# Kernel tuning notes

Hardware: AMD Instinct MI355X
Metric: run time of the kernel (lower is better)

The kernel has to match this reference:

```python
"""Hybrid bidirectional encoder layer with parallel head groups (Hymba-style).

One combined input projection feeds three token-mixer head groups that all read the
same RMS-normalised input:
  A: grouped-query attention, per-head RMS-normalised q/k, 2-D axial rotary positions
     over the token grid, dense bidirectional, swept in 128-query blocks;
  B: LongNet-style dilated sliding-window attention, 3 head groups with (window, dilation)
     = (128,1), (512,4), (2048,16), keys gathered by stride, T5 relative-position bias,
     group outputs weighted by their softmax denominators;
  M: cross-attention into 256 memory tokens.
Each group output is RMS-normalised, concatenated, and sent through one output
projection; sandwich RMSNorm around the mixer and around a squared-ReLU MLP.

Inputs:  x_prompt (BATCH, SEQ, D_MODEL), x_sample (DEC_BATCH, DEC_SEQ, D_MODEL),
         mem_prompt (BATCH, 256, D_MODEL), mem_sample (DEC_BATCH, 256, D_MODEL), weights.
Outputs: (y_prompt (BATCH, SEQ, D_MODEL), y_sample (DEC_BATCH, DEC_SEQ, D_MODEL)).
"""
import math
import jax, jax.numpy as jnp
from jax import lax
import numpy as np


D_MODEL = 2048
BATCH = 4
SEQ = 2048
DEPTH = 1
DEC_BATCH = 16
DEC_SEQ = 2048

HEAD_DIM = 128
N_HEADS_A = 6
N_KV_A = 2
GQA_GROUP = N_HEADS_A // N_KV_A
DIL_PAIRS = ((128, 1), (512, 4), (2048, 16))
N_DIL = len(DIL_PAIRS)
HEADS_PER_DIL = 2
N_HEADS_B = N_DIL * HEADS_PER_DIL
N_HEADS_M = 4
N_MEM = 256
WIDTH_A = N_HEADS_A * HEAD_DIM
WIDTH_B = N_HEADS_B * HEAD_DIM
WIDTH_M = N_HEADS_M * HEAD_DIM
MIX_WIDTH = WIDTH_A + WIDTH_B + WIDTH_M
IN_SIZES = (WIDTH_A, N_KV_A * HEAD_DIM, N_KV_A * HEAD_DIM, WIDTH_B, WIDTH_B, WIDTH_B, WIDTH_M)
IN_COLS = sum(IN_SIZES)
IN_SPLITS = tuple(int(c) for c in np.cumsum(IN_SIZES)[:-1])
D_FF = 4 * D_MODEL
GRID_W = 64
ROPE_THETA = 10000.0
ROPE_AXIS_DIM = HEAD_DIM // 2
ROPE_PAIRS = ROPE_AXIS_DIM // 2
NUM_BUCKETS = 32
MAX_DISTANCE = 1024
Q_BLOCK = 128
EPS = 1e-6
NEG_INF = -1e30
ATTN_SCALE = HEAD_DIM ** -0.5


def rms_norm(x, g):
    xf = x.astype(jnp.float32)
    y = xf * lax.rsqrt(jnp.mean(jnp.square(xf), axis=-1, keepdims=True) + EPS)
    return (y * g.astype(jnp.float32)).astype(x.dtype)


def t5_bucket(rel):
    """Bidirectional T5 bucket of rel = key_pos - query_pos (int32)."""
    nb = NUM_BUCKETS // 2
    max_exact = nb // 2
    base = jnp.where(rel > 0, nb, 0)
    n = jnp.abs(rel)
    nf = jnp.maximum(n, 1).astype(jnp.float32)
    large = max_exact + (jnp.log(nf / max_exact) / math.log(MAX_DISTANCE / max_exact)
                         * (nb - max_exact)).astype(jnp.int32)
    large = jnp.minimum(large, nb - 1)
    return base + jnp.where(n < max_exact, n, large)


def axial_rope_tables(seq_len):
    rows = seq_len // GRID_W
    row = jnp.repeat(jnp.arange(rows), GRID_W).astype(jnp.float32)
    col = jnp.tile(jnp.arange(GRID_W), rows).astype(jnp.float32)
    inv = ROPE_THETA ** (-(2.0 * jnp.arange(ROPE_PAIRS, dtype=jnp.float32)) / ROPE_AXIS_DIM)
    ang_r = (row[:, None] * inv)[:, None, :]
    ang_c = (col[:, None] * inv)[:, None, :]
    return jnp.cos(ang_r), jnp.sin(ang_r), jnp.cos(ang_c), jnp.sin(ang_c)


def _rotate(a, cos, sin):
    a1, a2 = a[..., :ROPE_PAIRS], a[..., ROPE_PAIRS:]
    return jnp.concatenate([a1 * cos - a2 * sin, a2 * cos + a1 * sin], axis=-1)


def apply_axial_rope(x, cos_r, sin_r, cos_c, sin_c):
    xf = x.astype(jnp.float32)
    xr = _rotate(xf[..., :ROPE_AXIS_DIM], cos_r, sin_r)
    xc = _rotate(xf[..., ROPE_AXIS_DIM:], cos_c, sin_c)
    return jnp.concatenate([xr, xc], axis=-1).astype(x.dtype)


def gqa_attention(q, k, v):
    B, S = q.shape[0], q.shape[1]
    nblk = S // Q_BLOCK
    qg = q.reshape(B, nblk, Q_BLOCK, N_KV_A, GQA_GROUP, HEAD_DIM).transpose(1, 0, 2, 3, 4, 5)

    def block(qi):
        s = jnp.einsum("bqkgd,bskd->bkgqs", qi, k).astype(jnp.float32) * ATTN_SCALE
        p = jax.nn.softmax(s, axis=-1).astype(v.dtype)
        return jnp.einsum("bkgqs,bskd->bqkgd", p, v)

    o = lax.map(block, qg)
    return o.transpose(1, 0, 2, 3, 4, 5).reshape(B, S, WIDTH_A)


def dilated_group(q, k, v, bias_tab, window, dil):
    """Bidirectional dilated sliding-window attention for one (window, dilation) group.

    q/k/v: (B, S, H, D). Query t attends to t + j*dil for |j| <= window // (2*dil).
    Positions are gathered by stride into dil residue subsequences, where the pattern is a
    dense band of half-width n_side, evaluated in banded blocks of n_side queries.
    Returns output (B, S, H, D) and log softmax denominator (B, S, H).
    """
    B, S, H, Dh = q.shape
    n_side = window // (2 * dil)
    band = n_side
    L = S // dil
    Lp = -(-L // band) * band
    nb = Lp // band

    def to_sub(x):
        x = x.reshape(B, L, dil, H, Dh).transpose(0, 2, 1, 3, 4)
        return jnp.pad(x, ((0, 0), (0, 0), (0, Lp - L), (0, 0), (0, 0)))

    def to_band(x):
        xp = jnp.pad(x, ((0, 0), (0, 0), (band, band), (0, 0), (0, 0)))
        xp = xp.reshape(B, dil, nb + 2, band, H, Dh)
        return jnp.concatenate([xp[:, :, :-2], xp[:, :, 1:-1], xp[:, :, 2:]], axis=3)

    qs = to_sub(q).reshape(B, dil, nb, band, H, Dh)
    kb = to_band(to_sub(k))
    vb = to_band(to_sub(v))

    i = jnp.arange(band)
    j = jnp.arange(3 * band)
    rel = j[None, :] - band - i[:, None]
    key_m = jnp.arange(nb)[:, None, None] * band - band + j[None, None, :]
    valid = (jnp.abs(rel) <= n_side)[None] & (key_m >= 0) & (key_m < L)
    bias = bias_tab[t5_bucket(rel * dil)].astype(jnp.float32).transpose(2, 0, 1)

    s = jnp.einsum("bcnqhd,bcnkhd->bcnhqk", qs, kb).astype(jnp.float32) * ATTN_SCALE
    s = jnp.where(valid[None, None, :, None], s + bias[None, None, None], NEG_INF)
    lse = jax.nn.logsumexp(s, axis=-1)
    p = jnp.exp(s - lse[..., None]).astype(v.dtype)
    o = jnp.einsum("bcnhqk,bcnkhd->bcnqhd", p, vb)
    o = o.reshape(B, dil, Lp, H, Dh)[:, :, :L].transpose(0, 2, 1, 3, 4).reshape(B, S, H, Dh)
    lse = lse.transpose(0, 1, 2, 4, 3).reshape(B, dil, Lp, H)[:, :, :L]
    lse = lse.transpose(0, 2, 1, 3).reshape(B, S, H)
    return o, lse


def dilated_attention(q, k, v, rel_bias):
    B, S = q.shape[0], q.shape[1]
    shp = (B, S, N_DIL, HEADS_PER_DIL, HEAD_DIM)
    q, k, v = q.reshape(shp), k.reshape(shp), v.reshape(shp)
    tab = rel_bias.reshape(NUM_BUCKETS, N_DIL, HEADS_PER_DIL)
    outs, lses = [], []
    for g, (window, dil) in enumerate(DIL_PAIRS):
        o, lse = dilated_group(q[:, :, g], k[:, :, g], v[:, :, g], tab[:, g], window, dil)
        outs.append(o)
        lses.append(lse)
    alpha = jax.nn.softmax(jnp.stack(lses), axis=0)
    o = alpha[..., None] * jnp.stack(outs).astype(jnp.float32)
    return o.transpose(1, 2, 0, 3, 4).reshape(B, S, WIDTH_B).astype(q.dtype)


def memory_attention(q, mem, mem_norm, w_mem_kv):
    B, S = q.shape[0], q.shape[1]
    q = q.reshape(B, S, N_HEADS_M, HEAD_DIM)
    kv = (rms_norm(mem, mem_norm) @ w_mem_kv).reshape(B, mem.shape[1], 2, N_HEADS_M, HEAD_DIM)
    s = jnp.einsum("bshd,bmhd->bhsm", q, kv[:, :, 0]).astype(jnp.float32) * ATTN_SCALE
    p = jax.nn.softmax(s, axis=-1).astype(q.dtype)
    return jnp.einsum("bhsm,bmhd->bshd", p, kv[:, :, 1]).reshape(B, S, WIDTH_M)


def encoder_layer(x, mem, rel_bias, pre_mix_norm, w_in, q_norm_a, k_norm_a, mem_norm,
                  w_mem_kv, out_norm_a, out_norm_b, out_norm_m, w_out, post_mix_norm,
                  pre_ffn_norm, w_up, w_down, post_ffn_norm):
    B, S, _ = x.shape
    h = rms_norm(x, pre_mix_norm)
    qa, ka, va, qb, kb, vb, qm = jnp.split(h @ w_in, IN_SPLITS, axis=-1)

    cos_r, sin_r, cos_c, sin_c = axial_rope_tables(S)
    qa = apply_axial_rope(rms_norm(qa.reshape(B, S, N_HEADS_A, HEAD_DIM), q_norm_a), cos_r, sin_r, cos_c, sin_c)
    ka = apply_axial_rope(rms_norm(ka.reshape(B, S, N_KV_A, HEAD_DIM), k_norm_a), cos_r, sin_r, cos_c, sin_c)
    o_a = gqa_attention(qa, ka, va.reshape(B, S, N_KV_A, HEAD_DIM))

    o_b = dilated_attention(qb, kb, vb, rel_bias)

    o_m = memory_attention(qm, mem, mem_norm, w_mem_kv)

    mix = jnp.concatenate([rms_norm(o_a, out_norm_a), rms_norm(o_b, out_norm_b),
                           rms_norm(o_m, out_norm_m)], axis=-1)
    x = x + rms_norm(mix @ w_out, post_mix_norm)

    h = rms_norm(x, pre_ffn_norm)
    u = jnp.square(jax.nn.relu(h @ w_up))
    return x + rms_norm(u @ w_down, post_ffn_norm)


def setup_inputs(seed: int = 0) -> dict:
    key = jax.random.key(seed)
    ks = jax.random.split(key, 24)

    def nrm(k, shape, scale):
        return jax.random.normal(k, shape, jnp.float32) * scale

    def gain(k, shape):
        return 1.0 + 0.02 * jax.random.normal(k, shape, jnp.float32)

    return {
        "x_prompt": nrm(ks[0], (BATCH, SEQ, D_MODEL), 1.0),
        "x_sample": nrm(ks[1], (DEC_BATCH, DEC_SEQ, D_MODEL), 1.0),
        "mem_prompt": nrm(ks[2], (BATCH, N_MEM, D_MODEL), 1.0),
        "mem_sample": nrm(ks[3], (DEC_BATCH, N_MEM, D_MODEL), 1.0),
        "rel_bias": nrm(ks[4], (NUM_BUCKETS, N_HEADS_B), 0.5),
        "pre_mix_norm": gain(ks[5], (DEPTH, D_MODEL)),
        "w_in": nrm(ks[6], (DEPTH, D_MODEL, IN_COLS), D_MODEL ** -0.5),
        "q_norm_a": gain(ks[7], (DEPTH, HEAD_DIM)),
        "k_norm_a": gain(ks[8], (DEPTH, HEAD_DIM)),
        "mem_norm": gain(ks[9], (DEPTH, D_MODEL)),
        "w_mem_kv": nrm(ks[10], (DEPTH, D_MODEL, 2 * WIDTH_M), D_MODEL ** -0.5),
        "out_norm_a": gain(ks[11], (DEPTH, WIDTH_A)),
        "out_norm_b": gain(ks[12], (DEPTH, WIDTH_B)),
        "out_norm_m": gain(ks[13], (DEPTH, WIDTH_M)),
        "w_out": nrm(ks[14], (DEPTH, MIX_WIDTH, D_MODEL), MIX_WIDTH ** -0.5),
        "post_mix_norm": gain(ks[15], (DEPTH, D_MODEL)),
        "pre_ffn_norm": gain(ks[16], (DEPTH, D_MODEL)),
        "w_up": nrm(ks[17], (DEPTH, D_MODEL, D_FF), D_MODEL ** -0.5),
        "w_down": nrm(ks[18], (DEPTH, D_FF, D_MODEL), D_FF ** -0.5),
        "post_ffn_norm": gain(ks[19], (DEPTH, D_MODEL)),
    }


def reference(x_prompt, x_sample, mem_prompt, mem_sample, rel_bias, pre_mix_norm, w_in,
              q_norm_a, k_norm_a, mem_norm, w_mem_kv, out_norm_a, out_norm_b, out_norm_m,
              w_out, post_mix_norm, pre_ffn_norm, w_up, w_down, post_ffn_norm):
    def trunk(x, mem):
        for l in range(DEPTH):
            x = encoder_layer(x, mem, rel_bias, pre_mix_norm[l], w_in[l], q_norm_a[l],
                              k_norm_a[l], mem_norm[l], w_mem_kv[l], out_norm_a[l],
                              out_norm_b[l], out_norm_m[l], w_out[l], post_mix_norm[l],
                              pre_ffn_norm[l], w_up[l], w_down[l], post_ffn_norm[l])
        return x

    y_prompt = trunk(x_prompt, mem_prompt)
    y_sample = trunk(x_sample, mem_sample)
    return (y_prompt, y_sample)
```

## Files before the change

### kernel.hip

```cpp
#include <hip/hip_runtime.h>
#include <hip/hip_cooperative_groups.h>
#include <cstdio>
#include <cstdint>
namespace cg = cooperative_groups;
namespace pg8 {
#define PG8_LAS __attribute__((address_space(3)))
typedef unsigned short bf16_t;
typedef short bf16x8 __attribute__((ext_vector_type(8)));
typedef float f32x4 __attribute__((ext_vector_type(4)));
typedef unsigned u32x4 __attribute__((ext_vector_type(4)));
constexpr int BM = 256, BK = 64, HALF = 128, HTB = HALF * BK * 2  , STAGE_BYTES = 8 * HTB, NXCD = 8, WGM = 8;

__host__ __device__ __forceinline__ int lds_byte(int r, int c) { const int st = (r >> 4) * 2 + (c >> 5), rr = r & 15, cc = c & 31, ob = rr * 64 + cc * 2; return st * 1024 + (ob ^ (((ob >> 9) & 1) << 5)); }
__host__ __device__ __forceinline__ void stage_rc(int b, int& R, int& C) { const int st = b / 1024, sb = b % 1024, swz = sb ^ (((sb >> 9) & 1) << 5); R = (st >> 1) * 16 + swz / 64; C = (st & 1) * 32 + (swz % 64) / 2; }
__host__ __device__ __forceinline__ int perm32(int rho) { const int n = rho >> 4, i = rho & 15; return 8 * (i >> 2) + 4 * n + (i & 3); }

struct Unit { int pm, pn; };
struct Gemm { const bf16_t* A; const bf16_t* Bt; int M, N, K; };

struct StaticOrder {
    int nM, nN, nwg, G, c;
    __host__ __device__ void init(int M, int N, int G_, int c_) { nM = M / BM; nN = N / BM; nwg = nM * nN; G = G_; c = c_; }
    __host__ __device__ bool next(int i, Unit& u) const {
        const long L = (long)i * G + c; if (L >= nwg) return false;
        int wgid = (int)L; { const int q = nwg / NXCD, r = nwg % NXCD, xcd = wgid % NXCD, off = wgid / NXCD; wgid = (xcd < r ? xcd * (q + 1) : r * (q + 1) + (xcd - r) * q) + off; }
        const int nig = WGM * nN, gid = wgid / nig, fm = gid * WGM, gsz = (nM - fm) < WGM ? (nM - fm) : WGM;
        u.pm = fm + ((wgid % nig) % gsz); u.pn = (wgid % nig) / gsz; return true;
    }
    __device__ __forceinline__ void a_ready(const Unit&) const {}
    __device__ __forceinline__ void done(const Unit&) const {}
};

__device__ __forceinline__ unsigned cvt_pk_bf16(float lo, float hi) { unsigned r; asm volatile("v_cvt_pk_bf16_f32 %0, %1, %2" : "=v"(r) : "v"(lo), "v"(hi)); return r; }
typedef float f32x2 __attribute__((ext_vector_type(2)));
template <int ACT, bool MEMSPLIT> struct EpiOut {
    static constexpr bool PERM = true, AFTER_DRAIN = false;
    static constexpr int SPLIT_PM = 160, SPLIT_PN = 16;
    bf16_t* O; int ldc; bf16_t* O2; int ldc2;
    __device__ __forceinline__ void operator()(const f32x4 (&acc)[2][2][4][2], const Unit& u, int wr, int wc, int fr, int fq) const {
        int row0 = u.pm * BM + wr * 64 + fr; int colt = u.pn * BM; bf16_t* base = O; int ld = ldc;
        if (MEMSPLIT) { if (u.pm >= SPLIT_PM) { base = O2; ld = ldc2; row0 -= SPLIT_PM * BM; colt -= SPLIT_PN * BM; } }
        const int col0 = colt + wc * 32 + 8 * fq;
#pragma unroll
        for (int ai = 0; ai < 2; ++ai)
#pragma unroll
            for (int m = 0; m < 4; ++m) { bf16_t* rowp = base + (size_t)(row0 + ai * HALF + m * 16) * ld + col0;
#pragma unroll
                for (int bj = 0; bj < 2; ++bj) { f32x4 v0 = acc[ai][bj][m][0], v1 = acc[ai][bj][m][1];
                    if (ACT == 2) {
#pragma unroll
                        for (int e = 0; e < 4; ++e) { const float a = fmaxf(v0[e], 0.f), b = fmaxf(v1[e], 0.f); v0[e] = a * a; v1[e] = b * b; } }
                    u32x4 w; w.x = cvt_pk_bf16(v0[0], v0[1]); w.y = cvt_pk_bf16(v0[2], v0[3]); w.z = cvt_pk_bf16(v1[0], v1[1]); w.w = cvt_pk_bf16(v1[2], v1[3]);
                    *(u32x4*)(rowp + bj * HALF) = w; } }
    }
};
struct OrderWithMem {
    StaticOrder so; int nextra;
    __host__ __device__ bool next(int i, Unit& u) const {
        const long L = (long)i * so.G + so.c; if (L < so.nwg) return so.next(i, u);
        const int e = (int)(L - so.nwg); if (e >= nextra) return false;
        u.pm = 160 + e % 20; u.pn = 16 + e / 20; return true;
    }
    __device__ __forceinline__ void a_ready(const Unit&) const {}
    __device__ __forceinline__ void done(const Unit&) const {}
};

template <class Epi, class Sched, bool ALIGN_EPI = false, bool SP2 = false>
__device__ __forceinline__ void gemm_phase(PG8_LAS unsigned char* lds, const Gemm g, const Sched& S, const Epi& E) {
    const int tid = threadIdx.x, wid = __builtin_amdgcn_readfirstlane(tid >> 6), lane = tid & 63, wr = wid >> 2, wc = wid & 3, fr = lane & 15, fq = lane >> 4;
    const int K = g.K, nt = K / BK;
    unsigned voffA[2], voffB[2];
#pragma unroll
    for (int i = 0; i < 2; ++i) { int R, C; stage_rc(tid * 16 + i * 8192, R, C); const int Rb = Epi::PERM ? ((R & ~31) + perm32(R & 31)) : R;
        voffA[i] = (unsigned)(R * K + C) * 2u; voffB[i] = (unsigned)(Rb * K + C) * 2u; }
    const size_t kstep = (size_t)(BK * 2);
    const size_t hstep = (size_t)HALF * K * 2;
    const size_t tstep = 2 * hstep;
    const unsigned ldsw = (unsigned)wid * 1024u;
    const int aoff = lds_byte(wr * 64 + fr, fq * 8), boff = lds_byte(wc * 32 + fr, fq * 8);
#define PG8_SA(b, h) (((b) * 2 + (h)) * HTB)
#define PG8_SB(b, h) ((4 + (b) * 2 + (h)) * HTB)
#define PG8_STAGE(bufoff, gbase, voff) do { _Pragma("unroll") for (int _i = 0; _i < 2; ++_i) \
        __builtin_amdgcn_global_load_lds((const unsigned*)((const char*)(gbase) + (voff)[_i]), (PG8_LAS unsigned*)(lds + (bufoff) + ldsw + _i * 8192), 16, 0, 0); } while (0)
#define PG8_LDA(dst, b, h) do { _Pragma("unroll") for (int m = 0; m < 4; ++m) _Pragma("unroll") for (int k = 0; k < 2; ++k) dst[m][k] = *(const PG8_LAS bf16x8*)(lds + PG8_SA(b, h) + aoff + m * 2048 + k * 1024); } while (0)
#define PG8_LDB(dst, b, h) do { _Pragma("unroll") for (int n = 0; n < 2; ++n) _Pragma("unroll") for (int k = 0; k < 2; ++k) dst[n][k] = *(const PG8_LAS bf16x8*)(lds + PG8_SB(b, h) + boff + n * 2048 + k * 1024); } while (0)
#define PG8_MMA(ai, bj, At, Bt) do { __builtin_amdgcn_s_setprio(1); _Pragma("unroll") for (int m = 0; m < 4; ++m) _Pragma("unroll") for (int n = 0; n < 2; ++n) _Pragma("unroll") for (int k = 0; k < 2; ++k) \
        acc[ai][bj][m][n] = __builtin_amdgcn_mfma_f32_16x16x32_bf16(Bt[n][k], At[m][k], acc[ai][bj][m][n], 0, 0, 0); __builtin_amdgcn_s_setprio(0); } while (0)
#define PG8_WAIT_V(n) asm volatile("s_waitcnt vmcnt(" #n ")" ::: "memory")
#define PG8_WAIT_L(n) asm volatile("s_waitcnt lgkmcnt(" #n ")" ::: "memory")
#define PG8_BAR __builtin_amdgcn_s_barrier()
#define PG8_SCHED __builtin_amdgcn_sched_barrier(0)
    Unit cur, nxt; int ui = 0;
    if (!S.next(0, cur)) return;
    f32x4 acc[2][2][4][2];
#pragma unroll
    for (int a = 0; a < 2; ++a)
#pragma unroll
        for (int b = 0; b < 2; ++b)
#pragma unroll
            for (int m = 0; m < 4; ++m)
#pragma unroll
                for (int n = 0; n < 2; ++n) acc[a][b][m][n] = (f32x4){0.f, 0.f, 0.f, 0.f};
    bf16x8 At[4][2], B0[2][2], B1[2][2];
    const char* cA = (const char*)g.A + (size_t)cur.pm * tstep; const char* cB = (const char*)g.Bt + (size_t)cur.pn * tstep;
    S.a_ready(cur);
    if constexpr (SP2) {
        PG8_STAGE(PG8_SB(0, 0), cB, voffB); PG8_STAGE(PG8_SB(0, 1), cB + hstep, voffB); PG8_STAGE(PG8_SA(0, 0), cA, voffA); PG8_STAGE(PG8_SA(0, 1), cA + hstep, voffA);
        if (wr == 1) PG8_BAR;
        PG8_WAIT_V(2); PG8_BAR;
        PG8_STAGE(PG8_SB(1, 0), cB + kstep, voffB); PG8_STAGE(PG8_SA(1, 0), cA + kstep, voffA); PG8_STAGE(PG8_SB(1, 1), cB + hstep + kstep, voffB);
        PG8_WAIT_V(6); PG8_BAR;
    } else {
        PG8_STAGE(PG8_SB(0, 0), cB, voffB); PG8_STAGE(PG8_SA(0, 0), cA, voffA); PG8_STAGE(PG8_SB(0, 1), cB + hstep, voffB); PG8_STAGE(PG8_SA(0, 1), cA + hstep, voffA);
        if (wr == 1) PG8_BAR;
        PG8_WAIT_V(4); PG8_BAR;
        PG8_STAGE(PG8_SB(1, 0), cB + kstep, voffB); PG8_STAGE(PG8_SA(1, 0), cA + kstep, voffA); PG8_STAGE(PG8_SB(1, 1), cB + hstep + kstep, voffB);
        PG8_WAIT_V(6); PG8_BAR;
    }
    for (;;) {
        const bool has_next = S.next(ui + 1, nxt);
        const char* nA = has_next ? (const char*)g.A + (size_t)nxt.pm * tstep : cA; const char* nB = has_next ? (const char*)g.Bt + (size_t)nxt.pn * tstep : cB;
        for (int t = 0; t < nt; t += 2) {
            const bool last = (t == nt - 2);
            const char* a1 = cA + (size_t)(t + 1) * kstep;
            const char* a2 = last ? nA : cA + (size_t)(t + 2) * kstep; const char* b2 = last ? nB : cB + (size_t)(t + 2) * kstep;
            const char* a3 = a2 + kstep; const char* b3 = b2 + kstep;
            if (last && has_next) S.a_ready(nxt);
            if constexpr (SP2) {
            PG8_LDB(B0, 0, 0); PG8_LDB(B1, 0, 1); PG8_SCHED; PG8_LDA(At, 0, 0); PG8_STAGE(PG8_SA(1, 1), a1 + hstep, voffA);
            PG8_WAIT_V(8); PG8_WAIT_L(0); PG8_BAR; PG8_MMA(0, 0, At, B0); PG8_MMA(0, 1, At, B1); PG8_BAR; PG8_SCHED;
            PG8_LDA(At, 0, 1); PG8_STAGE(PG8_SB(0, 0), b2, voffB); PG8_STAGE(PG8_SB(0, 1), b2 + hstep, voffB); PG8_STAGE(PG8_SA(0, 0), a2, voffA);
            PG8_WAIT_V(8); PG8_WAIT_L(0); PG8_BAR; PG8_MMA(1, 0, At, B0); PG8_MMA(1, 1, At, B1); PG8_BAR; PG8_SCHED;
            PG8_LDB(B0, 1, 0); PG8_LDB(B1, 1, 1); PG8_SCHED; PG8_LDA(At, 1, 0); PG8_STAGE(PG8_SA(0, 1), a2 + hstep, voffA);
            PG8_WAIT_V(8); PG8_WAIT_L(0); PG8_BAR; PG8_MMA(0, 0, At, B0); PG8_MMA(0, 1, At, B1); PG8_BAR; PG8_SCHED;
            PG8_LDA(At, 1, 1); PG8_STAGE(PG8_SB(1, 0), b3, voffB); PG8_STAGE(PG8_SB(1, 1), b3 + hstep, voffB); PG8_STAGE(PG8_SA(1, 0), a3, voffA);
            PG8_WAIT_V(8); PG8_WAIT_L(0); PG8_BAR; PG8_MMA(1, 0, At, B0); PG8_MMA(1, 1, At, B1); PG8_BAR; PG8_SCHED;
            } else {
            PG8_LDB(B0, 0, 0); PG8_SCHED; PG8_LDA(At, 0, 0); PG8_STAGE(PG8_SA(1, 1), a1 + hstep, voffA);
            PG8_WAIT_L(8); PG8_BAR; PG8_WAIT_L(0); PG8_MMA(0, 0, At, B0); PG8_BAR; PG8_SCHED;
            PG8_LDB(B1, 0, 1); PG8_STAGE(PG8_SB(0, 0), b2, voffB);
            PG8_BAR; PG8_WAIT_L(0); PG8_MMA(0, 1, At, B1); PG8_BAR;
            PG8_LDA(At, 0, 1); PG8_STAGE(PG8_SA(0, 0), a2, voffA);
// ... 199 lines not shown
  for (int r = 0; r < 16; ++r) { const int qo = wid * QBLK + crow(r, hi);
    long ot = qo; if (MODE == 1) ot = two ? ((qo & 127) * dil + (qo >> 7)) : qo * dil;
    bf16* Ow = Oh + ot * LDO + r32;
#pragma unroll
    for (int d0 = 0; d0 < 4; ++d0) Ow[d0 * 32] = f2bf(o[d0][r] * rli[r]); }
  if (MODE == 1) { if (hi == 0) lse_o[(long)qt * 6] = m_reg * SCALE + logf(l_reg); }
#undef KTOK0
#undef KPOS0
#undef SLOAD
#undef SWRITE
#undef SWAIT
#undef RESC
#undef MASK
}

__device__ __forceinline__ void attn_unit_band(const bf16* __restrict__ Qh, const bf16* __restrict__ Kh, const bf16* __restrict__ Vh, bf16* __restrict__ Oh,
                                               float* __restrict__ lse_o, const int ldk, const int NT, const int dil, const int two, const int m0, const int ms,
                                               const float* __restrict__ bias_g, char* lds) {
  constexpr int LDQ = 4096, LDO = 2048;
  const int tid = threadIdx.x, wid = tid >> 6, lane = tid & 63, r32 = lane & 31, hi = lane >> 5;
  bf16* V_lds = (bf16*)lds; bf16* K_lds = (bf16*)(lds + 2 * SHM_V);
  float* ws = (float*)(lds + 2 * SHM_V + 2 * SHM_K) + wid * 64; float* li_l = ws; float* al_l = ws + 32;
  float* biasL = (float*)(lds + 2 * SHM_V + 2 * SHM_K + NW * 64 * 4);
  float m_reg = MINIT, l_reg = 0; f32x16 o[4] = {}; bf16x8 qr[8];
  const int qi = wid * QBLK + r32;
  const int qt = two ? ((qi & 127) * dil + (qi >> 7)) : qi * dil, qpos = two ? ((qi & 127) + 4096 * (qi >> 7)) : (m0 + qi);
  const bf16* Qw = Qh + (long)qt * LDQ + hi * 8;
#pragma unroll
  for (int d0 = 0; d0 < 8; ++d0) qr[d0] = *reinterpret_cast<const bf16x8*>(Qw + d0 * 16);
  if (tid < 129) {
    const int rel = (tid - 64) * dil, n = rel < 0 ? -rel : rel; const float nf = (float)(n > 1 ? n : 1);
    int large = 8 + (int)(logf(nf * 0.125f) / 4.852030263919617f * 8.0f); large = large < 15 ? large : 15;
    const int bucket = (rel > 0 ? 16 : 0) + (n < 8 ? n : large);
    biasL[tid] = bias_g[bucket * 6] * (1.0f / SCALE);
  }
  const int sr = tid >> 4, sc = (tid & 15) * 8, vst0 = v_st(sr, sc), vst1 = v_st(32 + sr, sc);
  const int vb0 = (int)(uintptr_t)V_lds + v_rd_base(lane);
  const unsigned lo0 = (unsigned)(sr * dil * ldk + sc), lo1 = lo0 + (unsigned)(32 * dil * ldk);
  bf16x8 vs0, vs1, ks0, ks1;
#define KTOK0(j) (two ? ((64 * ((j) & 1)) * dil + ((j) >> 1)) : (ms + 64 * (j)) * dil)
#define KPOS0(j) (two ? (64 * ((j) & 1) + 4096 * ((j) >> 1)) : (ms + 64 * (j)))
#define SLOAD(j) do { const long tb_ = (long)__builtin_amdgcn_readfirstlane(KTOK0(j)) * ldk; const bf16* kt_ = Kh + tb_; const bf16* vt_ = Vh + tb_; \
    vs0 = *reinterpret_cast<const bf16x8*>(vt_ + lo0); vs1 = *reinterpret_cast<const bf16x8*>(vt_ + lo1); \
    ks0 = *reinterpret_cast<const bf16x8*>(kt_ + lo0); ks1 = *reinterpret_cast<const bf16x8*>(kt_ + lo1); } while (0)
  SLOAD(0);
  for (int j = 0; j < NT; ++j) {
    asm volatile("s_waitcnt vmcnt(0)" ::: "memory");
    __syncthreads();
    *(bf16x8*)((char*)V_lds + vst0) = vs0; *(bf16x8*)((char*)V_lds + vst1) = vs1;
    *(bf16x8*)((char*)K_lds + KSWZ(sr, sc * 2)) = ks0; *(bf16x8*)((char*)K_lds + KSWZ(32 + sr, sc * 2)) = ks1;
    __syncthreads();
    if (j + 1 < NT) SLOAD(j + 1);
    f32x16 p0, p1; float mn, al; bf16x8 pa0, pa1, pa2, pa3;
    SBAR(); qkt(p0, p1, K_lds, qr, r32, hi);
    band_mask(p0, p1, KPOS0(j) - qpos + 64, hi, biasL);
    partialSM(p0, p1, m_reg, mn, al);
    if (__any(al < 1.f)) { if (hi == 0) al_l[r32] = al; asm volatile("s_waitcnt lgkmcnt(0)" ::: "memory");
#pragma unroll
      for (int d = 0; d < 4; ++d)
#pragma unroll
        for (int r = 0; r < 16; ++r) o[d][r] *= al_l[crow(r, hi)]; }
    finishSM(p0, p1, al, l_reg, pa0, pa1, pa2, pa3); SBAR();
    pv_d0(o, vb0, pa0, pa1, pa2, pa3);
  }
  if (hi == 0) li_l[r32] = l_reg; asm volatile("s_waitcnt lgkmcnt(0)" ::: "memory");
  float rli[16];
#pragma unroll
  for (int r = 0; r < 16; ++r) rli[r] = __builtin_amdgcn_rcpf(li_l[crow(r, hi)]);
#pragma unroll
  for (int r = 0; r < 16; ++r) { const int qo = wid * QBLK + crow(r, hi);
    const long ot = two ? ((qo & 127) * dil + (qo >> 7)) : qo * dil;
    bf16* Ow = Oh + ot * LDO + r32;
#pragma unroll
    for (int d0 = 0; d0 < 4; ++d0) Ow[d0 * 32] = f2bf(o[d0][r] * rli[r]); }
  if (hi == 0) lse_o[(long)qt * 6] = m_reg * SCALE + logf(l_reg);
#undef KTOK0
#undef KPOS0
#undef SLOAD
}
#undef KSWZ
#undef SBAR
}
#define LAS __attribute__((address_space(3)))
typedef unsigned short bf16;
typedef float f32x4 __attribute__((ext_vector_type(4)));
typedef unsigned u32x4 __attribute__((ext_vector_type(4)));
typedef float f32x2 __attribute__((ext_vector_type(2)));

constexpr int NWAVES = 8;
constexpr int DM = 2048, SEQ = 2048, NB_P = 4, NB_S = 16, NBATCH = NB_P + NB_S;
constexpr int TOK_P = NB_P * SEQ, TOK = NBATCH * SEQ;
constexpr int NMEM = 256, MEMROWS = NBATCH * NMEM;
constexpr int INC = 4096, DFF = 8192, MEMKV = 1024;
constexpr int C_QA = 0, C_KA = 768, C_VA = 1024, C_QB = 1280, C_KB = 2048, C_VB = 2816, C_QM = 3584;
constexpr float EPS = 1e-6f;

constexpr size_t MiB = 1u << 20;
constexpr size_t WS_ROPE = 1 * MiB;
constexpr size_t WS_WIN = 2 * MiB, WS_WMEM = 18 * MiB;
constexpr size_t WS_WOUT = 22 * MiB, WS_WUP = 30 * MiB, WS_WDOWN = 62 * MiB;
constexpr size_t WS_LSE = 94 * MiB;
constexpr size_t WS_KVM = 96 * MiB;
constexpr size_t WS_H = 112 * MiB, WS_MEMN = 272 * MiB;
constexpr size_t WS_U = 296 * MiB;
constexpr size_t WS_END = WS_U + (size_t)TOK * DFF * 2;
static_assert(WS_WMEM == WS_WIN + (size_t)INC * DM * 2 && WS_MEMN == WS_H + (size_t)TOK * DM * 2, "contiguous operands");
static_assert(WS_LSE + (size_t)TOK * 6 * 4 <= WS_KVM && WS_KVM + (size_t)MEMROWS * MEMKV * 2 <= WS_H && WS_MEMN + (size_t)MEMROWS * DM * 2 <= WS_U, "ws map");

constexpr int RING_BYTES = 131072;
constexpr int LDS_BYTES = 147456;
static_assert(att::SHM_ATTN <= RING_BYTES && pg8::STAGE_BYTES <= RING_BYTES, "LDS map");

__device__ __forceinline__ float wave_sum(float v) {
#pragma unroll
    for (int o = 1; o < 64; o <<= 1) v += __shfl_xor(v, o);
    return v;
}
__device__ __forceinline__ unsigned f2bf(float f) { unsigned u = __builtin_bit_cast(unsigned, f); return (u + 0x7fffu + ((u >> 16) & 1u)) >> 16; }
__device__ __forceinline__ unsigned pk2(float lo, float hi) { return f2bf(lo) | (f2bf(hi) << 16); }
__device__ __forceinline__ float bflo(unsigned w) { return __uint_as_float(w << 16); }
__device__ __forceinline__ float bfhi(unsigned w) { return __uint_as_float(w & 0xffff0000u); }
__device__ __forceinline__ u32x4 pack8(const f32x4 a, const f32x4 b) { u32x4 o; o.x = pk2(a.x, a.y); o.y = pk2(a.z, a.w); o.z = pk2(b.x, b.y); o.w = pk2(b.z, b.w); return o; }
__device__ __forceinline__ void unpack8(const u32x4 w, f32x4& a, f32x4& b) { a = (f32x4){bflo(w.x), bfhi(w.x), bflo(w.y), bfhi(w.y)}; b = (f32x4){bflo(w.z), bfhi(w.z), bflo(w.w), bfhi(w.w)}; }
__device__ __forceinline__ float sumsq4(const f32x4 a) { return (a.x * a.x + a.y * a.y) + (a.z * a.z + a.w * a.w); }

__device__ __forceinline__ void p0_transpose_item(const float* __restrict__ W, int K, int N, bf16* __restrict__ WT, LAS float* scr, int item, int lane) {
    const int nblk = N / 32, kb = item / nblk, nb = item % nblk, k0 = 64 * kb, n0 = 32 * nb;
#pragma unroll 8
    for (int i = 0; i < 32; ++i) { const int kk = 2 * i + (lane >> 5); scr[kk * 33 + (lane & 31)] = W[(size_t)(k0 + kk) * N + n0 + (lane & 31)]; }
    asm volatile("s_waitcnt lgkmcnt(0)" ::: "memory");
    const int c = lane & 7;
#pragma unroll
    for (int j = 0; j < 4; ++j) { const int n = (lane >> 3) + 8 * j; const LAS float* s = scr + (8 * c) * 33 + n;
        u32x4 o; o.x = pk2(s[0 * 33], s[1 * 33]); o.y = pk2(s[2 * 33], s[3 * 33]); o.z = pk2(s[4 * 33], s[5 * 33]); o.w = pk2(s[6 * 33], s[7 * 33]);
        *(u32x4*)(WT + (size_t)(n0 + n) * K + k0 + 8 * c) = o; }
    asm volatile("s_waitcnt lgkmcnt(0)" ::: "memory");
}

__device__ __forceinline__ void rms_row_to_bf16(const float* __restrict__ src, const float* __restrict__ g, bf16* __restrict__ dst, int lane) {
    f32x4 v[4][2]; float ss = 0.f;
#pragma unroll
    for (int j = 0; j < 4; ++j) { const float* p = src + 8 * (lane + 64 * j); v[j][0] = *(const f32x4*)p; v[j][1] = *(const f32x4*)(p + 4); ss += sumsq4(v[j][0]) + sumsq4(v[j][1]); }
    const float rstd = 1.0f / sqrtf(wave_sum(ss) * (1.0f / DM) + EPS);
#pragma unroll
    for (int j = 0; j < 4; ++j) { const int c = 8 * (lane + 64 * j); const f32x4 g0 = *(const f32x4*)(g + c), g1 = *(const f32x4*)(g + c + 4);
        *(u32x4*)(dst + c) = pack8(v[j][0] * rstd * g0, v[j][1] * rstd * g1); }
}

struct Args { const float* in[20]; float* out; unsigned char* ws; int ph_lo, ph_hi; };
constexpr int N_PHASES = 10;

__global__ void __launch_bounds__(NWAVES * 64, 2) mk_fwd(Args args) {
    extern __shared__ __attribute__((aligned(16))) unsigned char lds[];
    cg::grid_group grid = cg::this_grid();
    const int tid = threadIdx.x, lane = tid & 63, wave = __builtin_amdgcn_readfirstlane(tid >> 6);
    const int G = gridDim.x, bid = blockIdx.x;
    const int gw = bid * NWAVES + wave, NGW = G * NWAVES;
    unsigned char* ws = args.ws;
    const float* x_p = args.in[0]; const float* x_s = args.in[1]; const float* mem_p = args.in[2]; const float* mem_s = args.in[3];
    const float* rel_bias = args.in[4]; const float* g_premix = args.in[5]; const float* w_in = args.in[6]; const float* g_qn = args.in[7]; const float* g_kn = args.in[8];
    const float* g_mem = args.in[9]; const float* w_mem = args.in[10]; const float* g_oa = args.in[11]; const float* g_ob = args.in[12]; const float* g_om = args.in[13];
    const float* w_out = args.in[14]; const float* g_postmix = args.in[15]; const float* g_preffn = args.in[16]; const float* w_up = args.in[17]; const float* w_down = args.in[18];
    const float* g_postffn = args.in[19];
    float* out = args.out;
    f32x2* ROPE = (f32x2*)(ws + WS_ROPE);
    bf16* WIN = (bf16*)(ws + WS_WIN); bf16* WMEM = (bf16*)(ws + WS_WMEM); bf16* WOUT = (bf16*)(ws + WS_WOUT); bf16* WUP = (bf16*)(ws + WS_WUP); bf16* WDOWN = (bf16*)(ws + WS_WDOWN);
    float* LSE = (float*)(ws + WS_LSE); bf16* KVM = (bf16*)(ws + WS_KVM); bf16* H = (bf16*)(ws + WS_H); bf16* U = (bf16*)(ws + WS_U);
    bf16* QKV = U; bf16* Y3 = U; bf16* MIX = H; bf16* H2 = H; bf16* Y5 = H;
    LAS unsigned char* ldsl = (LAS unsigned char*)lds;
    const int lo = args.ph_lo, hi = args.ph_hi;
#define IN(k) (lo <= (k) && (k) < hi)
#define SEAM(k) do { if (IN(k) && IN((k) + 1)) grid.sync(); } while (0)
#define XROW(m) ((m) < TOK_P ? x_p + (size_t)(m) * DM : x_s + (size_t)((m) - TOK_P) * DM)

    if (IN(0)) {
        LAS float* scr = (LAS float*)(ldsl + wave * 16384);
        constexpr int I_IN = (DM / 64) * (INC / 32), I_MEM = (DM / 64) * (MEMKV / 32), I_OUT = (DM / 64) * (DM / 32), I_UP = (DM / 64) * (DFF / 32), I_DN = (DFF / 64) * (DM / 32);
        constexpr int NITEMS = I_IN + I_MEM + I_OUT + I_UP + I_DN;
        for (int it = gw; it < NITEMS; it += NGW) {
            int r = it;
            if (r < I_IN) { p0_transpose_item(w_in, DM, INC, WIN, scr, r, lane); continue; } r -= I_IN;
            if (r < I_MEM) { p0_transpose_item(w_mem, DM, MEMKV, WMEM, scr, r, lane); continue; } r -= I_MEM;
            if (r < I_OUT) { p0_transpose_item(w_out, DM, DM, WOUT, scr, r, lane); continue; } r -= I_OUT;
            if (r < I_UP) { p0_transpose_item(w_up, DM, DFF, WUP, scr, r, lane); continue; } r -= I_UP;
            p0_transpose_item(w_down, DFF, DM, WDOWN, scr, r, lane);
        }
        { const int gt = bid * (NWAVES * 64) + tid; if (gt < 64 * 32) { const int pos = gt >> 5, j = gt & 31; const float inv = powf(10000.0f, -(2.0f * (float)j) / 64.0f); const float ang = (float)pos * inv;
            ROPE[gt] = (f32x2){cosf(ang), sinf(ang)}; } }
        for (int m = gw; m < TOK + MEMROWS; m += NGW) {
            const float* src; const float* g = g_premix;
            if (m < TOK) src = XROW(m);
            else { const int mm = m - TOK; g = g_mem; src = mm < NB_P * NMEM ? mem_p + (size_t)mm * DM : mem_s + (size_t)(mm - NB_P * NMEM) * DM; }
            rms_row_to_bf16(src, g, H + (size_t)m * DM, lane);
        }
    }
    SEAM(0);

    if (IN(1)) {
        pg8::Gemm g{H, WIN, TOK + MEMROWS, INC + MEMKV, DM}; pg8::OrderWithMem S; S.so.init(TOK, INC, G, bid); S.nextra = (MEMROWS / 256) * (MEMKV / 256);
        pg8::EpiOut<0, true> E{QKV, INC, KVM, MEMKV};
        pg8::gemm_phase<pg8::EpiOut<0, true>, pg8::OrderWithMem, true, true>(ldsl, g, S, E);
    }
    SEAM(1);

    if (IN(2)) {
        const int half = lane >> 5, j = lane & 31;
        const float gq1 = g_qn[64 * half + j], gq2 = g_qn[64 * half + j + 32], gk1 = g_kn[64 * half + j], gk2 = g_kn[64 * half + j + 32];
        for (int t = gw; t < TOK; t += NGW) {
            const int s = t & (SEQ - 1); const int pos = half ? (s & 63) : (s >> 6);
            const f32x2 cs = ROPE[pos * 32 + j];
            bf16* row = QKV + (size_t)t * INC + 64 * half + j;
#pragma unroll
            for (int h8 = 0; h8 < 8; ++h8) {
                const float x1 = bflo((unsigned)row[h8 * 128]), x2 = bflo((unsigned)row[h8 * 128 + 32]);
                const float rstd = 1.0f / sqrtf(wave_sum(x1 * x1 + x2 * x2) * (1.0f / 128.0f) + EPS);
                const float a1 = x1 * rstd * (h8 < 6 ? gq1 : gk1), a2 = x2 * rstd * (h8 < 6 ? gq2 : gk2);
                row[h8 * 128] = (bf16)f2bf(a1 * cs.x - a2 * cs.y); row[h8 * 128 + 32] = (bf16)f2bf(a2 * cs.x + a1 * cs.y);
            }
        }
    }
    SEAM(2);

    if (IN(3)) {
        constexpr int NA = NBATCH * 6 * 8, NBU = NBATCH * 6 * 8, NMU = NBATCH * 4 * 8;
        for (int u = bid; u < NA; u += G) {
            const int qb = u & 7, hq = (u >> 3) % 6, b = u / 48; const size_t r0 = (size_t)b * SEQ;
            att::attn_unit<0>(QKV + (r0 + qb * 256) * INC + C_QA + hq * 128, QKV + r0 * INC + C_KA + (hq / 3) * 128, QKV + r0 * INC + C_VA + (hq / 3) * 128,
                              MIX + (r0 + qb * 256) * DM + hq * 128, nullptr, INC, SEQ / 64, 1, 0, 0, 0, nullptr, (char*)lds);
        }
        __syncthreads();
        for (int v = (bid + 64) % G; v < NBU; v += G) {
            const int chunk = v & 7, head = (v >> 3) % 6, b = v / 48, gi = head >> 1; const size_t r0 = (size_t)b * SEQ;
            int dil, two, m0, ms, c, NT;
            if (gi == 0) { dil = 1; two = 0; c = 0; m0 = 256 * chunk; NT = 6; ms = min(max(m0 - 64, 0), SEQ - 384); }
            else if (gi == 1) { dil = 4; two = 0; c = chunk >> 1; m0 = 256 * (chunk & 1); NT = 6; ms = min(max(m0 - 64, 0), SEQ / 4 - 384); }
            else { dil = 16; two = 1; c = 2 * chunk; m0 = 0; ms = 0; NT = 4; }
            const size_t rq = r0 + c + (size_t)m0 * dil, rk = r0 + c;
            att::attn_unit_band(QKV + rq * INC + C_QB + head * 128, QKV + rk * INC + C_KB + head * 128, QKV + rk * INC + C_VB + head * 128,
                                MIX + rq * DM + 768 + head * 128, LSE + rq * 6 + head, INC, NT, dil, two, m0, ms, rel_bias + head, (char*)lds);
        }
        __syncthreads();
        for (int v = (bid + 128) % G; v < NMU; v += G) {
            const int qb = v & 7, hm = (v >> 3) & 3, b = v >> 5; const size_t r0 = (size_t)b * SEQ;
            att::attn_unit<0>(QKV + (r0 + qb * 256) * INC + C_QM + hm * 128, KVM + (size_t)b * NMEM * MEMKV + hm * 128, KVM + (size_t)b * NMEM * MEMKV + 512 + hm * 128,
                              MIX + (r0 + qb * 256) * DM + 1536 + hm * 128, nullptr, MEMKV, NMEM / 64, 1, 0, 0, 0, nullptr, (char*)lds);
        }
    }
    SEAM(3);

    if (IN(4)) {
        for (int t = gw; t < TOK; t += NGW) {
            bf16* row = MIX + (size_t)t * DM; const float* ls = LSE + (size_t)t * 6;
            float al[6];
            { float l[6];
#pragma unroll
              for (int i = 0; i < 6; ++i) l[i] = ls[i];
#pragma unroll
              for (int hp = 0; hp < 2; ++hp) { const float mx = fmaxf(fmaxf(l[hp], l[2 + hp]), l[4 + hp]);
                const float e0 = __expf(l[hp] - mx), e1 = __expf(l[2 + hp] - mx), e2 = __expf(l[4 + hp] - mx), inv = 1.0f / (e0 + e1 + e2);
                al[hp] = e0 * inv; al[2 + hp] = e1 * inv; al[4 + hp] = e2 * inv; } }
            f32x4 v[4][2]; float ssA = 0.f, ssB = 0.f, ssM = 0.f;
#pragma unroll
            for (int j = 0; j < 4; ++j) { const int c = 8 * (lane + 64 * j); unpack8(*(const u32x4*)(row + c), v[j][0], v[j][1]);
                const int seg = c < 768 ? 0 : (c < 1536 ? 1 : 2);
                if (seg == 1) { const int hb = (c - 768) >> 7; float a = al[0];
#pragma unroll
                    for (int i = 1; i < 6; ++i) a = (hb == i) ? al[i] : a;
                    v[j][0] = v[j][0] * a; v[j][1] = v[j][1] * a; }
                const float q = sumsq4(v[j][0]) + sumsq4(v[j][1]);
                ssA += seg == 0 ? q : 0.f; ssB += seg == 1 ? q : 0.f; ssM += seg == 2 ? q : 0.f; }
            const float rA = 1.0f / sqrtf(wave_sum(ssA) * (1.0f / 768.0f) + EPS), rB = 1.0f / sqrtf(wave_sum(ssB) * (1.0f / 768.0f) + EPS), rM = 1.0f / sqrtf(wave_sum(ssM) * (1.0f / 512.0f) + EPS);
#pragma unroll
            for (int j = 0; j < 4; ++j) { const int c = 8 * (lane + 64 * j); const int seg = c < 768 ? 0 : (c < 1536 ? 1 : 2);
                const float* gp = seg == 0 ? g_oa + c : (seg == 1 ? g_ob + (c - 768) : g_om + (c - 1536)); const float r = seg == 0 ? rA : (seg == 1 ? rB : rM);
                const f32x4 g0 = *(const f32x4*)gp, g1 = *(const f32x4*)(gp + 4);
                *(u32x4*)(row + c) = pack8(v[j][0] * r * g0, v[j][1] * r * g1); }
        }
    }
    SEAM(4);

    if (IN(5)) {
        pg8::Gemm g{MIX, WOUT, TOK, DM, DM}; pg8::StaticOrder S; S.init(TOK, DM, G, bid);
        pg8::EpiOut<0, false> E{Y3, DM, nullptr, 0};
        pg8::gemm_phase<pg8::EpiOut<0, false>, pg8::StaticOrder, true, true>(ldsl, g, S, E);
    }
    SEAM(5);

    if (IN(6)) {
        for (int t = gw; t < TOK; t += NGW) {
            const float* xr = XROW(t); const bf16* yr = Y3 + (size_t)t * DM; float* orow = out + (size_t)t * DM;
            f32x4 v[4][2]; float ss = 0.f;
#pragma unroll
            for (int j = 0; j < 4; ++j) { const int c = 8 * (lane + 64 * j); unpack8(*(const u32x4*)(yr + c), v[j][0], v[j][1]); ss += sumsq4(v[j][0]) + sumsq4(v[j][1]); }
            const float r3 = 1.0f / sqrtf(wave_sum(ss) * (1.0f / DM) + EPS); float s1 = 0.f;
#pragma unroll
            for (int j = 0; j < 4; ++j) { const int c = 8 * (lane + 64 * j);
                const f32x4 g0 = *(const f32x4*)(g_postmix + c), g1 = *(const f32x4*)(g_postmix + c + 4), x0 = *(const f32x4*)(xr + c), x1 = *(const f32x4*)(xr + c + 4);
                v[j][0] = x0 + v[j][0] * r3 * g0; v[j][1] = x1 + v[j][1] * r3 * g1;
                *(f32x4*)(orow + c) = v[j][0]; *(f32x4*)(orow + c + 4) = v[j][1]; s1 += sumsq4(v[j][0]) + sumsq4(v[j][1]); }
            const float r1 = 1.0f / sqrtf(wave_sum(s1) * (1.0f / DM) + EPS);
#pragma unroll
            for (int j = 0; j < 4; ++j) { const int c = 8 * (lane + 64 * j); const f32x4 g0 = *(const f32x4*)(g_preffn + c), g1 = *(const f32x4*)(g_preffn + c + 4);
                *(u32x4*)(H2 + (size_t)t * DM + c) = pack8(v[j][0] * r1 * g0, v[j][1] * r1 * g1); }
        }
    }
    SEAM(6);

    if (IN(7)) {
        pg8::Gemm g{H2, WUP, TOK, DFF, DM}; pg8::StaticOrder S; S.init(TOK, DFF, G, bid);
        pg8::EpiOut<2, false> E{U, DFF, nullptr, 0};
        pg8::gemm_phase<pg8::EpiOut<2, false>, pg8::StaticOrder, true, true>(ldsl, g, S, E);
    }
    SEAM(7);

    if (IN(8)) {
        pg8::Gemm g{U, WDOWN, TOK, DM, DFF}; pg8::StaticOrder S; S.init(TOK, DM, G, bid);
        pg8::EpiOut<0, false> E{Y5, DM, nullptr, 0};
        pg8::gemm_phase<pg8::EpiOut<0, false>, pg8::StaticOrder, true, true>(ldsl, g, S, E);
    }
    SEAM(8);

    if (IN(9)) {
        for (int t = gw; t < TOK; t += NGW) {
            const bf16* yr = Y5 + (size_t)t * DM; float* orow = out + (size_t)t * DM;
            f32x4 v[4][2]; float ss = 0.f;
#pragma unroll
            for (int j = 0; j < 4; ++j) { const int c = 8 * (lane + 64 * j); unpack8(*(const u32x4*)(yr + c), v[j][0], v[j][1]); ss += sumsq4(v[j][0]) + sumsq4(v[j][1]); }
            const float r5 = 1.0f / sqrtf(wave_sum(ss) * (1.0f / DM) + EPS);
#pragma unroll
            for (int j = 0; j < 4; ++j) { const int c = 8 * (lane + 64 * j);
                const f32x4 g0 = *(const f32x4*)(g_postffn + c), g1 = *(const f32x4*)(g_postffn + c + 4), x0 = *(const f32x4*)(orow + c), x1 = *(const f32x4*)(orow + c + 4);
                *(f32x4*)(orow + c) = x0 + v[j][0] * r5 * g0; *(f32x4*)(orow + c + 4) = x1 + v[j][1] * r5 * g1; }
        }
    }
#undef IN
#undef SEAM
#undef XROW
}

#ifndef MK_N_LAUNCHES
#define MK_N_LAUNCHES 1
#endif
extern "C" void kernel_launch(void* const* d_in, const int* in_sizes, int n_in, void* d_out, int out_size, void* d_ws, size_t ws_size, hipStream_t stream) {
    static int grid = 0;
    if (grid == 0) {
        if (n_in != 20 || in_sizes[0] != TOK_P * DM || in_sizes[1] != (TOK - TOK_P) * DM || out_size != TOK * DM || ws_size < WS_END) {
            fprintf(stderr, "kernel_launch: shape mismatch: n_in %d in0 %d in1 %d out %d ws %zu (need %zu); nothing launched\n", n_in, n_in > 0 ? in_sizes[0] : -1, n_in > 1 ? in_sizes[1] : -1, out_size, ws_size, (size_t)WS_END);
            grid = -1; return; }
        int dev = 0, cus = 0, per_cu = 0;
        if (hipGetDevice(&dev) != hipSuccess || hipDeviceGetAttribute(&cus, hipDeviceAttributeMultiprocessorCount, dev) != hipSuccess) { fprintf(stderr, "kernel_launch: device query failed\n"); grid = -1; return; }
        if (hipFuncSetAttribute((const void*)mk_fwd, hipFuncAttributeMaxDynamicSharedMemorySize, LDS_BYTES) != hipSuccess) { fprintf(stderr, "kernel_launch: hipFuncSetAttribute failed\n"); grid = -1; return; }
        if (hipOccupancyMaxActiveBlocksPerMultiprocessor(&per_cu, (const void*)mk_fwd, NWAVES * 64, LDS_BYTES) != hipSuccess || per_cu < 1) { fprintf(stderr, "kernel_launch: occupancy query says %d\n", per_cu); per_cu = 1; }
        (void)hipGetLastError();
        grid = cus * per_cu;
    }
    if (grid < 0) return;
    Args a{};
    for (int i = 0; i < 20; ++i) a.in[i] = (const float*)d_in[i];
    a.out = (float*)d_out; a.ws = (unsigned char*)d_ws;
#if MK_N_LAUNCHES == 1
    a.ph_lo = 0; a.ph_hi = N_PHASES;
    void* kargs[] = {&a};
    const hipError_t e = hipLaunchCooperativeKernel((const void*)mk_fwd, dim3(grid), dim3(NWAVES * 64), kargs, LDS_BYTES, stream);
    if (e != hipSuccess) fprintf(stderr, "kernel_launch: cooperative launch failed: %s (grid %d)\n", hipGetErrorString(e), grid);
#else
    for (int p = 0; p < N_PHASES; ++p) { a.ph_lo = p; a.ph_hi = p + 1; hipLaunchKernelGGL(mk_fwd, dim3(grid), dim3(NWAVES * 64), LDS_BYTES, stream, a); }
#endif
}
```

Baseline: 4.202 ms.

## Replace cooperative grid sync with hierarchical per-XCD atomic barrier

Swaps grid.sync() at most phase seams for a custom two-level barrier. Workgroups first count arrivals per XCD, then one leader per XCD joins a top-level counter, all held in a workspace header that is zeroed with a memset before each launch. The aim is to cut the cost of cooperative grid synchronisation. It also adds REP_* macros that repeat work for profiling, all defaulting to 1. The risks are relying on the XCC_ID hardware register, spin timeouts, an extra memset per call, and the barrier words overlapping the workspace start, which may alias WS_ROPE data at offset 0.

```diff
diff --git a/kernel.hip b/kernel.hip
--- a/kernel.hip
+++ b/kernel.hip
@@ -3,6 +3,15 @@
 #include <cstdio>
 #include <cstdint>
 namespace cg = cooperative_groups;
+#ifndef REP_GEMM
+#define REP_GEMM 1
+#endif
+#ifndef REP_ATTN
+#define REP_ATTN 1
+#endif
+#ifndef REP_ROW
+#define REP_ROW 1
+#endif
 namespace pg8 {
 #define PG8_LAS __attribute__((address_space(3)))
 typedef unsigned short bf16_t;
@@ -22,6 +31,9 @@
     int nM, nN, nwg, G, c;
     __host__ __device__ void init(int M, int N, int G_, int c_) { nM = M / BM; nN = N / BM; nwg = nM * nN; G = G_; c = c_; }
     __host__ __device__ bool next(int i, Unit& u) const {
+#if REP_GEMM > 1
+        { const int per = nwg / G; if (i >= per * REP_GEMM) return false; i = i % per; }
+#endif
         const long L = (long)i * G + c; if (L >= nwg) return false;
         int wgid = (int)L; { const int q = nwg / NXCD, r = nwg % NXCD, xcd = wgid % NXCD, off = wgid / NXCD; wgid = (xcd < r ? xcd * (q + 1) : r * (q + 1) + (xcd - r) * q) + off; }
         const int nig = WGM * nN, gid = wgid / nig, fm = gid * WGM, gsz = (nM - fm) < WGM ? (nM - fm) : WGM;
@@ -57,7 +69,12 @@
 struct OrderWithMem {
     StaticOrder so; int nextra;
     __host__ __device__ bool next(int i, Unit& u) const {
+#if REP_GEMM > 1
+        const int per = so.nwg / so.G; if (i < per * REP_GEMM) return so.next(i, u);
+        const long L = (long)(i - per * (REP_GEMM - 1)) * so.G + so.c;
+#else
         const long L = (long)i * so.G + so.c; if (L < so.nwg) return so.next(i, u);
+#endif
         const int e = (int)(L - so.nwg); if (e >= nextra) return false;
         u.pm = 160 + e % 20; u.pn = 16 + e / 20; return true;
     }
@@ -423,6 +440,73 @@
 #undef SBAR
 }
 #define LAS __attribute__((address_space(3)))
+#define XB_TMO      128
+#define XB_XCNT(j)  (256  + 64 * (j))
+#define XB_XSUB(j)  (1280 + 64 * (j))
+#define XB_XGEN(j)  (2304 + 64 * (j))
+#define XB_TOP      3328
+#define XB_TOPGEN   3392
+#define XCD_BAR_WORDS 3456
+#define XB_SPIN_CAP (1u << 18)
+
+__device__ __forceinline__ unsigned xb_ld(unsigned* p)              { return __hip_atomic_load(p, __ATOMIC_RELAXED, __HIP_MEMORY_SCOPE_AGENT); }
+__device__ __forceinline__ unsigned xb_add(unsigned* p, unsigned v) { return __hip_atomic_fetch_add(p, v, __ATOMIC_RELAXED, __HIP_MEMORY_SCOPE_AGENT); }
+__device__ __forceinline__ unsigned xb_xcc_id() { return (unsigned)__builtin_amdgcn_s_getreg((3 << 11) | 20) & 0xFu; }
+#define XB_SPIN(cond, bar) do { unsigned _sp = 0; while (cond) { __builtin_amdgcn_s_sleep(1); \
+    if ((++_sp & 255u) == 0u) { if (xb_ld(&(bar)[XB_TMO])) break; if (_sp > XB_SPIN_CAP) { atomicAdd(&(bar)[XB_TMO], 1u); break; } } } } while (0)
+
+struct XcdBarrier {
+    unsigned* bar; unsigned x;
+    volatile LAS unsigned* st;
+};
+
+__device__ __forceinline__ XcdBarrier xcd_barrier_post(unsigned* bar, volatile LAS unsigned* st) {
+    XcdBarrier b; b.bar = bar; b.x = xb_xcc_id(); b.st = st;
+    if (threadIdx.x == 0) (void)xb_add(&bar[XB_XCNT(b.x)], 1u);
+    return b;
+}
+__device__ __forceinline__ void xcd_barrier_complete(unsigned* bar, unsigned x, unsigned& nloc, unsigned& nx) {
+    const unsigned G = gridDim.x * gridDim.y * gridDim.z;
+    unsigned sum, cnt, mine, sp = 0u;
+    for (;;) {
+        sum = 0u; cnt = 0u; mine = 0u;
+#pragma unroll
+        for (unsigned j = 0; j < 16; ++j) { const unsigned c = xb_ld(&bar[XB_XCNT(j)]); sum += c; cnt += (c > 0u) ? 1u : 0u; mine = (j == x) ? c : mine; }
+        if (sum == G) break;
+        __builtin_amdgcn_s_sleep(1);
+        if ((++sp & 255u) == 0u) { if (xb_ld(&bar[XB_TMO])) break; if (sp > XB_SPIN_CAP) { atomicAdd(&bar[XB_TMO], 1u); break; } }
+    }
+    nloc = mine > 0u ? mine : 1u; nx = cnt > 0u ? cnt : 1u;
+}
+
+__device__ __forceinline__ void xcd_barrier(const XcdBarrier& b) {
+    asm volatile("s_waitcnt vmcnt(0)" ::: "memory");
+    __syncthreads();
+    if (threadIdx.x == 0) {
+        unsigned* bar = b.bar;
+        __builtin_amdgcn_s_waitcnt(0);
+        unsigned nloc = b.st[0], nx = b.st[1];
+        if (nloc == 0u) { xcd_barrier_complete(bar, b.x, nloc, nx); b.st[0] = nloc; b.st[1] = nx; }
+        const unsigned old = xb_add(&bar[XB_XSUB(b.x)], 1u);
+        const unsigned gen = old / nloc;
+        if (old + 1u == (gen + 1u) * nloc) {
+            __builtin_amdgcn_fence(__ATOMIC_RELEASE, "agent");
+            asm volatile("s_waitcnt vmcnt(0)" ::: "memory");
+            const unsigned og = xb_add(&bar[XB_TOP], 1u);
+            const unsigned tg = og / nx;
+            if (og + 1u == (tg + 1u) * nx) xb_add(&bar[XB_TOPGEN], 1u);
+            else XB_SPIN(xb_ld(&bar[XB_TOPGEN]) == tg, bar);
+            __builtin_amdgcn_fence(__ATOMIC_ACQUIRE, "agent");
+            xb_add(&bar[XB_XGEN(b.x)], 1u);
+            asm volatile("s_waitcnt vmcnt(0)" ::: "memory");
+        } else {
+            XB_SPIN(xb_ld(&bar[XB_XGEN(b.x)]) == gen, bar);
+            __builtin_amdgcn_fence(__ATOMIC_ACQUIRE, "agent");
+            asm volatile("s_waitcnt vmcnt(0)" ::: "memory");
+        }
+    }
+    __syncthreads();
+}
 typedef unsigned short bf16;
 typedef float f32x4 __attribute__((ext_vector_type(4)));
 typedef unsigned u32x4 __attribute__((ext_vector_type(4)));
@@ -510,8 +594,16 @@
     bf16* QKV = U; bf16* Y3 = U; bf16* MIX = H; bf16* H2 = H; bf16* Y5 = H;
     LAS unsigned char* ldsl = (LAS unsigned char*)lds;
     const int lo = args.ph_lo, hi = args.ph_hi;
+    volatile LAS unsigned* MISC = (volatile LAS unsigned*)(ldsl + RING_BYTES);
+    if (tid < 64) MISC[tid] = 0u;
+    __syncthreads();
+    XcdBarrier xbar; xbar.bar = (unsigned*)ws; xbar.x = 0; xbar.st = MISC + 8;
+    if (hi - lo > 1) xbar = xcd_barrier_post((unsigned*)ws, MISC + 8);
 #define IN(k) (lo <= (k) && (k) < hi)
-#define SEAM(k) do { if (IN(k) && IN((k) + 1)) grid.sync(); } while (0)
+#ifndef REP_SYNC
+#define REP_SYNC 1
+#endif
+#define SEAM(k) do { if (IN(k) && IN((k) + 1)) { for (int s_ = 0; s_ < REP_SYNC; ++s_) { if ((k) == 0) grid.sync(); else xcd_barrier(xbar); } } } while (0)
 #define XROW(m) ((m) < TOK_P ? x_p + (size_t)(m) * DM : x_s + (size_t)((m) - TOK_P) * DM)
 
     if (IN(0)) {
@@ -564,13 +656,13 @@
 
     if (IN(3)) {
         constexpr int NA = NBATCH * 6 * 8, NBU = NBATCH * 6 * 8, NMU = NBATCH * 4 * 8;
-        for (int u = bid; u < NA; u += G) {
+        for (int uu = bid; uu < NA * REP_ATTN; uu += G) { const int u = uu % NA;
             const int qb = u & 7, hq = (u >> 3) % 6, b = u / 48; const size_t r0 = (size_t)b * SEQ;
             att::attn_unit<0>(QKV + (r0 + qb * 256) * INC + C_QA + hq * 128, QKV + r0 * INC + C_KA + (hq / 3) * 128, QKV + r0 * INC + C_VA + (hq / 3) * 128,
                               MIX + (r0 + qb * 256) * DM + hq * 128, nullptr, INC, SEQ / 64, 1, 0, 0, 0, nullptr, (char*)lds);
         }
         __syncthreads();
-        for (int v = (bid + 64) % G; v < NBU; v += G) {
+        for (int vv = (bid + 64) % G; vv < NBU * REP_ATTN; vv += G) { const int v = vv % NBU;
             const int chunk = v & 7, head = (v >> 3) % 6, b = v / 48, gi = head >> 1; const size_t r0 = (size_t)b * SEQ;
             int dil, two, m0, ms, c, NT;
             if (gi == 0) { dil = 1; two = 0; c = 0; m0 = 256 * chunk; NT = 6; ms = min(max(m0 - 64, 0), SEQ - 384); }
@@ -581,7 +673,7 @@
                                 MIX + rq * DM + 768 + head * 128, LSE + rq * 6 + head, INC, NT, dil, two, m0, ms, rel_bias + head, (char*)lds);
         }
         __syncthreads();
-        for (int v = (bid + 128) % G; v < NMU; v += G) {
+        for (int vv = (bid + 128) % G; vv < NMU * REP_ATTN; vv += G) { const int v = vv % NMU;
             const int qb = v & 7, hm = (v >> 3) & 3, b = v >> 5; const size_t r0 = (size_t)b * SEQ;
             att::attn_unit<0>(QKV + (r0 + qb * 256) * INC + C_QM + hm * 128, KVM + (size_t)b * NMEM * MEMKV + hm * 128, KVM + (size_t)b * NMEM * MEMKV + 512 + hm * 128,
                               MIX + (r0 + qb * 256) * DM + 1536 + hm * 128, nullptr, MEMKV, NMEM / 64, 1, 0, 0, 0, nullptr, (char*)lds);
@@ -696,6 +788,7 @@
         grid = cus * per_cu;
     }
     if (grid < 0) return;
+    if (hipMemsetAsync(d_ws, 0, 16384, stream) != hipSuccess) { fprintf(stderr, "kernel_launch: memset failed\n"); return; }
     Args a{};
     for (int i = 0; i < 20; ++i) a.in[i] = (const float*)d_in[i];
     a.out = (float*)d_out; a.ws = (unsigned char*)d_ws;
```

Measured after the change: 4.146 ms. No clear change (-1.3%).
